# Optimization experiments

Hardware: AMD Instinct MI355X
Metric: run time of the kernel (lower is better)

Reference implementation:

```python
"""Two interleaved layers of a hybrid causal decoder trunk.

Layer i uses token mixer (i mod 2): layer 0 = MoBA block-sparse attention, layer 1 =
differential attention. Each layer has one pre-RMSNorm attention sub-layer. A single
combined input projection is partitioned into the self-mixer heads (3/4 of the mixing
width) and 4 memory cross-attention heads (1/4 of the width). The concatenated head
outputs go through one output projection. A pre-RMSNorm dense SwiGLU FFN follows.

Inputs:  x (BATCH, SEQ, D_MODEL) f32, mem (BATCH, 256, D_MODEL) f32,
         positions (BATCH, SEQ) int32, plus per-layer weights.
Output:  (BATCH, SEQ, D_MODEL).
"""
import math
import jax, jax.numpy as jnp
from jax import lax

D_MODEL = 4096
BATCH = 1
SEQ = 8192
DEPTH = 2

HEAD_DIM = 128
MIX_WIDTH = D_MODEL
MEM_WIDTH = MIX_WIDTH // 4
SELF_WIDTH = MIX_WIDTH - MEM_WIDTH
MOBA_HEADS = SELF_WIDTH // HEAD_DIM
DIFF_HEADS = SELF_WIDTH // (2 * HEAD_DIM)
MEM_HEADS = 4
MEM_HEAD_DIM = MEM_WIDTH // MEM_HEADS
MEM_LEN = 256
PROJ_WIDTH = 3 * SELF_WIDTH + MEM_WIDTH
ROT_DIM = HEAD_DIM // 4
ROPE_THETA = 500000.0
MOBA_BLOCK = 256
MOBA_TOPK = 3
MOBA_Q_CHUNK = 32
ATTN_Q_BLOCK = 128
_FF_RAW = (8 * D_MODEL + 2) // 3
D_FF = ((_FF_RAW + 255) // 256) * 256
N_DIFF = DEPTH // 2
NORM_EPS = 1e-6
SUBLN_EPS = 1e-5


f32 = jnp.float32


def _rms(x, g, eps=NORM_EPS):
    xf = x.astype(f32)
    y = xf * lax.rsqrt(jnp.mean(xf * xf, axis=-1, keepdims=True) + eps)
    return (y * g.astype(f32)).astype(x.dtype)


def _rope_tables(positions):
    inv = ROPE_THETA ** (-jnp.arange(0, ROT_DIM, 2, dtype=f32) / ROT_DIM)
    ang = positions.astype(f32)[..., None] * inv
    return jnp.cos(ang), jnp.sin(ang)


def _partial_rope(x, cos, sin):
    c = cos[:, :, None, :].astype(x.dtype)
    s = sin[:, :, None, :].astype(x.dtype)
    half = ROT_DIM // 2
    x1 = x[..., :half]
    x2 = x[..., half:ROT_DIM]
    return jnp.concatenate([x1 * c - x2 * s, x2 * c + x1 * s, x[..., ROT_DIM:]], axis=-1)


def _moba_attention(q, k, v):
    B, S, H, D = q.shape
    n_blk = -(-S // MOBA_BLOCK)
    pad = n_blk * MOBA_BLOCK - S
    n_sel = min(MOBA_TOPK, max(n_blk - 1, 1))
    scale = HEAD_DIM ** -0.5
    widths = ((0, 0), (0, pad), (0, 0), (0, 0))
    kb = jnp.pad(k, widths).reshape(B, n_blk, MOBA_BLOCK, H, D).transpose(0, 3, 1, 2, 4)
    vb = jnp.pad(v, widths).reshape(B, n_blk, MOBA_BLOCK, H, D).transpose(0, 3, 1, 2, 4)
    counts = jnp.clip(S - jnp.arange(n_blk) * MOBA_BLOCK, 1, MOBA_BLOCK).astype(f32)
    k_mean = (kb.astype(f32).sum(axis=3) / counts[None, None, :, None]).astype(q.dtype)
    n_chunk = S // MOBA_Q_CHUNK
    q_chunks = jnp.moveaxis(q.transpose(0, 2, 1, 3).reshape(B, H, n_chunk, MOBA_Q_CHUNK, D), 2, 0)
    b_idx = jnp.arange(B)[:, None, None, None]
    h_idx = jnp.arange(H)[None, :, None, None]
    blk_ids = jnp.arange(n_blk)

    def chunk(args):
        qc, c = args
        start = c * MOBA_Q_CHUNK
        b0 = start // MOBA_BLOCK
        t = start + jnp.arange(MOBA_Q_CHUNK)
        gate = jnp.einsum('bhqd,bhnd->bhqn', qc, k_mean).astype(f32)
        gate = jnp.where(blk_ids < b0, gate, -jnp.inf)
        _, sel = lax.top_k(gate, n_sel)
        valid = sel < b0
        k_sel = kb[b_idx, h_idx, sel]
        v_sel = vb[b_idx, h_idx, sel]
        s_sel = jnp.einsum('bhqd,bhqnkd->bhqnk', qc, k_sel).astype(f32) * scale
        s_sel = jnp.where(valid[..., None], s_sel, -jnp.inf).reshape(B, H, MOBA_Q_CHUNK, n_sel * MOBA_BLOCK)
        k_own = lax.dynamic_index_in_dim(kb, b0, axis=2, keepdims=False)
        v_own = lax.dynamic_index_in_dim(vb, b0, axis=2, keepdims=False)
        s_own = jnp.einsum('bhqd,bhkd->bhqk', qc, k_own).astype(f32) * scale
        key_pos = b0 * MOBA_BLOCK + jnp.arange(MOBA_BLOCK)
        s_own = jnp.where(key_pos[None, :] <= t[:, None], s_own, -jnp.inf)
        p = jax.nn.softmax(jnp.concatenate([s_sel, s_own], axis=-1), axis=-1).astype(v.dtype)
        p_sel = p[..., :n_sel * MOBA_BLOCK].reshape(B, H, MOBA_Q_CHUNK, n_sel, MOBA_BLOCK)
        p_own = p[..., n_sel * MOBA_BLOCK:]
        return (jnp.einsum('bhqnk,bhqnkd->bhqd', p_sel, v_sel)
                + jnp.einsum('bhqk,bhkd->bhqd', p_own, v_own))

    out = lax.map(chunk, (q_chunks, jnp.arange(n_chunk)))
    out = jnp.moveaxis(out, 0, 2).reshape(B, H, S, D).transpose(0, 2, 1, 3)
    return out.reshape(B, S, H * D)


def _diff_attention(q, k, v, lam):
    B, S, H, _, D = q.shape
    scale = D ** -0.5
    n_blk = S // ATTN_Q_BLOCK
    q_blocks = jnp.moveaxis(q.reshape(B, n_blk, ATTN_Q_BLOCK, H, 2, D), 1, 0)
    key_pos = jnp.arange(S)

    def block(args):
        qb, c = args
        t = c * ATTN_Q_BLOCK + jnp.arange(ATTN_Q_BLOCK)
        s = jnp.einsum('bqhcd,bkhcd->bhcqk', qb, k).astype(f32) * scale
        s = jnp.where(key_pos[None, :] <= t[:, None], s, -jnp.inf)
        p = jax.nn.softmax(s, axis=-1)
        a = p[:, :, 0] - lam * p[:, :, 1]
        return jnp.einsum('bhqk,bkhe->bqhe', a.astype(v.dtype), v)

    out = lax.map(block, (q_blocks, jnp.arange(n_blk)))
    return jnp.moveaxis(out, 0, 1).reshape(B, S, H, 2 * D)


def _mem_attention(qm, km, vm):
    B, S = qm.shape[:2]
    s = jnp.einsum('bqhd,bmhd->bhqm', qm, km).astype(f32) * (MEM_HEAD_DIM ** -0.5)
    p = jax.nn.softmax(s, axis=-1).astype(vm.dtype)
    return jnp.einsum('bhqm,bmhd->bqhd', p, vm).reshape(B, S, MEM_WIDTH)


def setup_inputs(seed: int = 0) -> dict:
    key = jax.random.key(seed)
    ks = jax.random.split(key, 24)

    def nrm(k, shape, scale):
        return jax.random.normal(k, shape, f32) * scale

    def gain(k, shape):
        return 1.0 + 0.02 * jax.random.normal(k, shape, f32)

    return {
        'x': nrm(ks[0], (BATCH, SEQ, D_MODEL), 1.0),
        'mem': nrm(ks[1], (BATCH, MEM_LEN, D_MODEL), 1.0),
        'positions': jnp.broadcast_to(jnp.arange(SEQ, dtype=jnp.int32)[None, :], (BATCH, SEQ)),
        'g_attn_norm': gain(ks[2], (DEPTH, D_MODEL)),
        'w_in': nrm(ks[3], (DEPTH, D_MODEL, PROJ_WIDTH), D_MODEL ** -0.5),
        'w_out': nrm(ks[4], (DEPTH, MIX_WIDTH, D_MODEL), MIX_WIDTH ** -0.5),
        'g_qnorm': gain(ks[5], (DEPTH, HEAD_DIM)),
        'g_knorm': gain(ks[6], (DEPTH, HEAD_DIM)),
        'g_mem_qnorm': gain(ks[7], (DEPTH, MEM_HEAD_DIM)),
        'g_mem_knorm': gain(ks[8], (DEPTH, MEM_HEAD_DIM)),
        'g_mem_norm': gain(ks[9], (D_MODEL,)),
        'w_mem_kv': nrm(ks[10], (D_MODEL, 2 * MEM_WIDTH), D_MODEL ** -0.5),
        'lambda_q1': nrm(ks[11], (N_DIFF, HEAD_DIM), 0.1),
        'lambda_k1': nrm(ks[12], (N_DIFF, HEAD_DIM), 0.1),
        'lambda_q2': nrm(ks[13], (N_DIFF, HEAD_DIM), 0.1),
        'lambda_k2': nrm(ks[14], (N_DIFF, HEAD_DIM), 0.1),
        'g_subln': gain(ks[15], (N_DIFF, 2 * HEAD_DIM)),
        'g_ffn_norm': gain(ks[16], (DEPTH, D_MODEL)),
        'w_gate': nrm(ks[17], (DEPTH, D_MODEL, D_FF), D_MODEL ** -0.5),
        'w_up': nrm(ks[18], (DEPTH, D_MODEL, D_FF), D_MODEL ** -0.5),
        'w_down': nrm(ks[19], (DEPTH, D_FF, D_MODEL), D_FF ** -0.5),
    }


def reference(x, mem, positions, g_attn_norm, w_in, w_out, g_qnorm, g_knorm,
              g_mem_qnorm, g_mem_knorm, g_mem_norm, w_mem_kv, lambda_q1, lambda_k1,
              lambda_q2, lambda_k2, g_subln, g_ffn_norm, w_gate, w_up, w_down):
    B, S, _ = x.shape
    M = mem.shape[1]
    cos, sin = _rope_tables(positions)
    mkv = _rms(mem, g_mem_norm) @ w_mem_kv
    mk_raw = mkv[..., :MEM_WIDTH].reshape(B, M, MEM_HEADS, MEM_HEAD_DIM)
    mv = mkv[..., MEM_WIDTH:].reshape(B, M, MEM_HEADS, MEM_HEAD_DIM)

    for i in range(DEPTH):
        h = _rms(x, g_attn_norm[i])
        proj = h @ w_in[i]
        qs = proj[..., :SELF_WIDTH]
        ks_ = proj[..., SELF_WIDTH:2 * SELF_WIDTH]
        vs = proj[..., 2 * SELF_WIDTH:3 * SELF_WIDTH]
        qm = proj[..., 3 * SELF_WIDTH:]
        if i % 2 == 0:
            q = _partial_rope(_rms(qs.reshape(B, S, MOBA_HEADS, HEAD_DIM), g_qnorm[i]), cos, sin)
            k = _partial_rope(_rms(ks_.reshape(B, S, MOBA_HEADS, HEAD_DIM), g_knorm[i]), cos, sin)
            v = vs.reshape(B, S, MOBA_HEADS, HEAD_DIM)
            self_out = _moba_attention(q, k, v)
        else:
            j = i // 2
            q = _partial_rope(_rms(qs.reshape(B, S, 2 * DIFF_HEADS, HEAD_DIM), g_qnorm[i]), cos, sin)
            k = _partial_rope(_rms(ks_.reshape(B, S, 2 * DIFF_HEADS, HEAD_DIM), g_knorm[i]), cos, sin)
            q = q.reshape(B, S, DIFF_HEADS, 2, HEAD_DIM)
            k = k.reshape(B, S, DIFF_HEADS, 2, HEAD_DIM)
            v = vs.reshape(B, S, DIFF_HEADS, 2 * HEAD_DIM)
            lam_init = 0.8 - 0.6 * math.exp(-0.3 * i)
            lam = (jnp.exp(jnp.sum(lambda_q1[j].astype(f32) * lambda_k1[j].astype(f32)))
                   - jnp.exp(jnp.sum(lambda_q2[j].astype(f32) * lambda_k2[j].astype(f32)))
                   + lam_init)
            o = _diff_attention(q, k, v, lam)
            o = _rms(o, g_subln[j], SUBLN_EPS) * (1.0 - lam_init)
            self_out = o.reshape(B, S, SELF_WIDTH)
        qmh = _rms(qm.reshape(B, S, MEM_HEADS, MEM_HEAD_DIM), g_mem_qnorm[i])
        kmh = _rms(mk_raw, g_mem_knorm[i])
        mem_out = _mem_attention(qmh, kmh, mv)
        x = x + jnp.concatenate([self_out, mem_out], axis=-1) @ w_out[i]
        f = _rms(x, g_ffn_norm[i])
        x = x + (jax.nn.silu(f @ w_gate[i]) * (f @ w_up[i])) @ w_down[i]
    return x
```

## Files before the change

### kernel.hip

```cpp
#include <hip/hip_runtime.h>
#include <cstdio>
#include <cstdint>

#ifndef MK_ONE_LAUNCH
#define MK_ONE_LAUNCH 1
#endif

constexpr int SEQ = 8192, DM = 4096, PW = 10240, SELF_W = 3072, MEM_W = 1024, DFF = 11008, NGU = 2 * DFF, MEML = 256, HD = 128;
constexpr int NHEAD = 24;
constexpr int NBLK = SEQ / 256;
constexpr int OPW = 48 * HD;
constexpr float NORM_EPS = 1e-6f, SUBLN_EPS = 1e-5f;
constexpr float LAM_INIT = 0.35550906759096934f;

enum { IN_X = 0, IN_MEM, IN_POS, IN_GATTN, IN_WIN, IN_WOUT, IN_GQ, IN_GK, IN_GMQ, IN_GMK, IN_GMEM, IN_WMEMKV, IN_LQ1, IN_LK1, IN_LQ2, IN_LK2, IN_GSUB, IN_GFFN, IN_WGATE, IN_WUP, IN_WDOWN, N_IN };

constexpr size_t MiB = 1u << 20;
constexpr size_t SZ_WIN = (size_t)PW * DM * 2, SZ_WOUT = (size_t)DM * DM * 2, SZ_WGU = (size_t)NGU * DM * 2, SZ_WDN = (size_t)DM * DFF * 2;
constexpr size_t WS_CTL = 0, CTL_ZERO_BYTES = 64 * 1024;
constexpr size_t WS_WIN = 1 * MiB;
constexpr size_t WS_WOUT = WS_WIN + 2 * SZ_WIN;
constexpr size_t WS_WGU = WS_WOUT + 2 * SZ_WOUT;
constexpr size_t WS_WDN = WS_WGU + 2 * SZ_WGU;
constexpr size_t WS_XB = WS_WDN + 2 * SZ_WDN;
constexpr size_t WS_PROJ = WS_XB + (size_t)SEQ * DM * 2;
constexpr size_t WS_ATT = WS_PROJ + (size_t)SEQ * PW * 2;
constexpr size_t WS_HID = WS_ATT + (size_t)SEQ * OPW * 2;
constexpr size_t WS_OP = WS_HID + (size_t)SEQ * DFF * 2;
constexpr size_t WS_PM = WS_OP + (size_t)SEQ * OPW * 2;
constexpr size_t WS_SSA = WS_PM + (size_t)SEQ * MEM_W * 2;
constexpr size_t WS_SSB = WS_SSA + 1 * MiB;
constexpr size_t WS_CS = WS_SSB + 1 * MiB;
constexpr size_t WS_MKV = WS_CS + 1 * MiB;
constexpr size_t WS_KMN = WS_MKV + 2 * MiB;
constexpr size_t WS_VT = WS_KMN + 1 * MiB;
constexpr size_t WS_KSUM = WS_VT + 1 * MiB;
constexpr size_t WS_SEL = WS_KSUM + 2 * MiB;
constexpr size_t WS_PS = WS_SEL + 1 * MiB;
constexpr size_t WS_END = WS_PS + 1 * MiB;
constexpr int CW_TMO = 0, CW_BAR = 4096;

constexpr int RING_BYTES = 131072;
constexpr int EXCH_OFF = RING_BYTES;
constexpr int MISC_OFF = EXCH_OFF + 4096;
constexpr int LDS_BYTES = 147456;
static_assert(MISC_OFF + 256 <= LDS_BYTES, "LDS map");

#define GAS __attribute__((address_space(1)))
#define LAS __attribute__((address_space(3)))
typedef unsigned short bf16;
typedef unsigned v4u __attribute__((ext_vector_type(4)));
typedef unsigned v2u __attribute__((ext_vector_type(2)));
typedef float f32x4 __attribute__((ext_vector_type(4)));
typedef float f32x2 __attribute__((ext_vector_type(2)));
typedef float f32x16 __attribute__((ext_vector_type(16)));
typedef short bf16x8 __attribute__((ext_vector_type(8)));
typedef short s16x4 __attribute__((ext_vector_type(4)));
typedef GAS unsigned gu32;
#define RLX_AGENT __ATOMIC_RELAXED, __HIP_MEMORY_SCOPE_AGENT
#define LDS_WAIT() asm volatile("s_waitcnt lgkmcnt(0)" ::: "memory")
#define VM_WAIT() asm volatile("s_waitcnt vmcnt(0)" ::: "memory")

__device__ __forceinline__ unsigned cvt_pk_bf16(float lo, float hi) { unsigned r; asm volatile("v_cvt_pk_bf16_f32 %0, %1, %2" : "=v"(r) : "v"(lo), "v"(hi)); return r; }
__device__ __forceinline__ float bf_lo(unsigned w) { return __uint_as_float(w << 16); }
__device__ __forceinline__ float bf_hi(unsigned w) { return __uint_as_float(w & 0xffff0000u); }
__device__ __forceinline__ float wave_sum(float v) {
#pragma unroll
    for (int o = 1; o < 64; o <<= 1) v += __shfl_xor(v, o);
    return v;
}

namespace pg8 {
// ... 53 lines not shown
#pragma unroll
        for (int ai = 0; ai < 2; ++ai)
#pragma unroll
            for (int m = 0; m < 4; ++m) { const int row = row0 + ai * HALF + m * 16; const float rs = row_rstd(ss, row, inv_d, eps);
                const f32x4 g0 = acc[ai][0][m][0] * rs, g1 = acc[ai][0][m][1] * rs, u0 = acc[ai][1][m][0] * rs, u1 = acc[ai][1][m][1] * rs;
                u32x4 w; w.x = cvt_pk_bf16(silu_mul(g0[0], u0[0]), silu_mul(g0[1], u0[1])); w.y = cvt_pk_bf16(silu_mul(g0[2], u0[2]), silu_mul(g0[3], u0[3]));
                w.z = cvt_pk_bf16(silu_mul(g1[0], u1[0]), silu_mul(g1[1], u1[1])); w.w = cvt_pk_bf16(silu_mul(g1[2], u1[2]), silu_mul(g1[3], u1[3]));
                *(u32x4*)(O + (size_t)row * ldc + col0) = w; }
    }
};
template <bool STATS> struct EpiRes {
    static constexpr bool PERM = true, AFTER_DRAIN = false;
    const float* base; float* out; bf16_t* xb; float* ss; int ldc; PG8_LAS float* exch;
    __device__ __forceinline__ void operator()(const f32x4 (&acc)[2][2][4][2], const Unit& u, int wr, int wc, int fr, int fq) const {
        const int row0 = u.pm * BM + wr * 64 + fr, col0 = u.pn * BM + wc * 32 + 8 * fq;
#pragma unroll
        for (int ai = 0; ai < 2; ++ai)
#pragma unroll
            for (int m = 0; m < 4; ++m) { const int row = row0 + ai * HALF + m * 16; const size_t off = (size_t)row * ldc + col0; float q = 0.f;
#pragma unroll
                for (int bj = 0; bj < 2; ++bj) { const f32x4 b0 = *(const f32x4*)(base + off + bj * HALF), b1 = *(const f32x4*)(base + off + bj * HALF + 4);
                    const f32x4 o0 = b0 + acc[ai][bj][m][0], o1 = b1 + acc[ai][bj][m][1];
                    *(f32x4*)(out + off + bj * HALF) = o0; *(f32x4*)(out + off + bj * HALF + 4) = o1;
                    if (STATS) { q += (o0[0] * o0[0] + o0[1] * o0[1]) + (o0[2] * o0[2] + o0[3] * o0[3]) + (o1[0] * o1[0] + o1[1] * o1[1]) + (o1[2] * o1[2] + o1[3] * o1[3]);
                        u32x4 w; w.x = cvt_pk_bf16(o0[0], o0[1]); w.y = cvt_pk_bf16(o0[2], o0[3]); w.z = cvt_pk_bf16(o1[0], o1[1]); w.w = cvt_pk_bf16(o1[2], o1[3]);
                        *(u32x4*)(xb + off + bj * HALF) = w; } }
                if (STATS) { q += __shfl_xor(q, 16); q += __shfl_xor(q, 32); if (fq == 0) exch[(ai * HALF + wr * 64 + m * 16 + fr) * 4 + wc] = q; }
                asm volatile("" ::: "memory"); }
        if (STATS) {
            asm volatile("s_waitcnt lgkmcnt(0)" ::: "memory"); __builtin_amdgcn_s_barrier(); asm volatile("" ::: "memory");
            const int t = threadIdx.x;
            if (t < 256) { const f32x4 p = *(const PG8_LAS f32x4*)(exch + t * 4); ss[(size_t)(u.pm * BM + t) * 16 + u.pn] = (p[0] + p[1]) + (p[2] + p[3]); }
        }
    }
};
struct EpiMemS {
    static constexpr bool PERM = true, AFTER_DRAIN = false;
    bf16_t* P; float* ps;
    __device__ __forceinline__ void operator()(const f32x4 (&acc)[2][2][4][2], const Unit& u, int wr, int wc, int fr, int fq) const {
        const int row0 = u.pm * BM + wr * 64 + fr, col0 = u.pn * BM + wc * 32 + 8 * fq; constexpr float C = 0.0625f * 1.4426950408889634f;
#pragma unroll
        for (int ai = 0; ai < 2; ++ai)
#pragma unroll
            for (int m = 0; m < 4; ++m) { const int row = row0 + ai * HALF + m * 16;
#pragma unroll
                for (int bj = 0; bj < 2; ++bj) { const f32x4 a0 = acc[ai][bj][m][0], a1 = acc[ai][bj][m][1];
                    u32x4 w; w.x = cvt_pk_bf16(__builtin_amdgcn_exp2f(a0[0] * C), __builtin_amdgcn_exp2f(a0[1] * C)); w.y = cvt_pk_bf16(__builtin_amdgcn_exp2f(a0[2] * C), __builtin_amdgcn_exp2f(a0[3] * C));
                    w.z = cvt_pk_bf16(__builtin_amdgcn_exp2f(a1[0] * C), __builtin_amdgcn_exp2f(a1[1] * C)); w.w = cvt_pk_bf16(__builtin_amdgcn_exp2f(a1[2] * C), __builtin_amdgcn_exp2f(a1[3] * C));
                    *(u32x4*)(P + (size_t)row * MEM_W + col0 + bj * HALF) = w;
                    float q = ((bf_lo(w.x) + bf_hi(w.x)) + (bf_lo(w.y) + bf_hi(w.y))) + ((bf_lo(w.z) + bf_hi(w.z)) + (bf_lo(w.w) + bf_hi(w.w)));
                    q += __shfl_xor(q, 16); q += __shfl_xor(q, 32);
                    if (fq == 0) ps[((size_t)row * 4 + u.pn) * 8 + bj * 4 + wc] = q; } }
    }
};
struct EpiMemO {
    static constexpr bool PERM = true, AFTER_DRAIN = false;
    bf16_t* O; const float* ps;
    __device__ __forceinline__ void operator()(const f32x4 (&acc)[2][2][4][2], const Unit& u, int wr, int wc, int fr, int fq) const {
        const int row0 = u.pm * BM + wr * 64 + fr, col0 = SELF_W + u.pn * BM + wc * 32 + 8 * fq;
#pragma unroll
        for (int ai = 0; ai < 2; ++ai)
#pragma unroll
            for (int m = 0; m < 4; ++m) { const int row = row0 + ai * HALF + m * 16;
                const f32x4* lp = (const f32x4*)(ps + ((size_t)row * 4 + u.pn) * 8); const f32x4 la = lp[0], lb = lp[1];
                const float rl = 1.0f / (((la[0] + la[1]) + (la[2] + la[3])) + ((lb[0] + lb[1]) + (lb[2] + lb[3])));
#pragma unroll
// ... 308 lines not shown
        if ((++sp & 255u) == 0u) { if (xb_ld(&bar[XB_TMO])) break; if (sp > XB_SPIN_CAP) { atomicAdd(&bar[XB_TMO], 1u); break; } }
    }
    nloc = mine > 0u ? mine : 1u; nx = cnt > 0u ? cnt : 1u;
}
__device__ __forceinline__ void xcd_barrier(const XcdBarrier& b) {
    asm volatile("s_waitcnt vmcnt(0)" ::: "memory");
    __syncthreads();
    if (threadIdx.x == 0) {
        unsigned* bar = b.bar;
        __builtin_amdgcn_s_waitcnt(0);
        unsigned nloc = b.st[0], nx = b.st[1];
        if (nloc == 0u) { xcd_barrier_complete(bar, b.x, nloc, nx); b.st[0] = nloc; b.st[1] = nx; }
        const unsigned old = xb_add(&bar[XB_XSUB(b.x)], 1u);
        const unsigned gen = old / nloc;
        if (old + 1u == (gen + 1u) * nloc) {
            __builtin_amdgcn_fence(__ATOMIC_RELEASE, "agent");
            asm volatile("s_waitcnt vmcnt(0)" ::: "memory");
            const unsigned og = xb_add(&bar[XB_TOP], 1u);
            const unsigned tg = og / nx;
            if (og + 1u == (tg + 1u) * nx) xb_add(&bar[XB_TOPGEN], 1u);
            else XB_SPIN(xb_ld(&bar[XB_TOPGEN]) == tg, bar);
            __builtin_amdgcn_fence(__ATOMIC_ACQUIRE, "agent");
            xb_add(&bar[XB_XGEN(b.x)], 1u);
            asm volatile("s_waitcnt vmcnt(0)" ::: "memory");
        } else {
            XB_SPIN(xb_ld(&bar[XB_XGEN(b.x)]) == gen, bar);
            __builtin_amdgcn_fence(__ATOMIC_ACQUIRE, "agent");
            asm volatile("s_waitcnt vmcnt(0)" ::: "memory");
        }
    }
    __syncthreads();
}

constexpr int NWAVES = 8;
struct Args { const void* in[N_IN]; float* out; unsigned char* ws; int ph_lo, ph_hi; };
static_assert(sizeof(Args) == (N_IN + 2) * 8 + 8, "Args has no padding");

struct Frame {
    LAS unsigned char* lds; char* ldsg; unsigned char* ws; int tid, lane, wave, vcu, G;
};
__device__ __forceinline__ Frame phase_frame(const Frame& F0) {
    Frame F = F0; int t = threadIdx.x; asm volatile("" : "+v"(t)); size_t z = 0; asm volatile("" : "+s"(z));
    F.tid = t; F.lane = t & 63; F.wave = __builtin_amdgcn_readfirstlane(t >> 6); F.ws = F0.ws + z; return F;
}

__device__ __forceinline__ void p0_transpose_item(const float* W, const float* gk, int K, int N, bf16* WT, int rowmode, LAS float* scr, int item, int lane) {
    const int nblk = N / 32, kb = item / nblk, nb = item - kb * nblk, k0 = 64 * kb, n0 = 32 * nb;
#pragma unroll 8
    for (int i = 0; i < 32; ++i) { const int kk = 2 * i + (lane >> 5); float w = W[(size_t)(k0 + kk) * N + n0 + (lane & 31)]; if (gk) w *= gk[k0 + kk]; scr[kk * 33 + (lane & 31)] = w; }
    LDS_WAIT(); asm volatile("" ::: "memory");
    const int c = lane & 7;
    const int rbase = rowmode == 0 ? n0 : ((n0 >> 7) * 256 + (n0 & 127) + (rowmode == 2 ? 128 : 0));
#pragma unroll
    for (int j = 0; j < 4; ++j) { const int n = (lane >> 3) + 8 * j; const LAS float* s = scr + (8 * c) * 33 + n;
        v4u o; o.x = cvt_pk_bf16(s[0 * 33], s[1 * 33]); o.y = cvt_pk_bf16(s[2 * 33], s[3 * 33]); o.z = cvt_pk_bf16(s[4 * 33], s[5 * 33]); o.w = cvt_pk_bf16(s[6 * 33], s[7 * 33]);
        *(GAS v4u*)(WT + (size_t)(rbase + n) * K + k0 + 8 * c) = o; }
    LDS_WAIT(); asm volatile("" ::: "memory");
}

__device__ __forceinline__ void p0_prologue(const Frame& F0, const Args& a) {
    const Frame F = phase_frame(F0);
    LAS float* scr = (LAS float*)(F.lds + F.wave * 16384);
    const int gw = F.vcu * NWAVES + F.wave, NGW = F.G * NWAVES;
    constexpr int I_IN = (DM / 64) * (PW / 32), I_OUT = (DM / 64) * (DM / 32), I_G = (DM / 64) * (DFF / 32), I_D = (DFF / 64) * (DM / 32);
    constexpr int I_LAYER = I_IN + I_OUT + 2 * I_G + I_D;
    for (int it = gw; it < 2 * I_LAYER; it += NGW) {
        const int l = it >= I_LAYER ? 1 : 0; int r = it - l * I_LAYER;
        if (r < I_IN) { p0_transpose_item((const float*)a.in[IN_WIN] + (size_t)l * DM * PW, (const float*)a.in[IN_GATTN] + l * DM, DM, PW, (bf16*)(F.ws + WS_WIN + l * SZ_WIN), 0, scr, r, F.lane); continue; } r -= I_IN;
        if (r < I_OUT) { p0_transpose_item((const float*)a.in[IN_WOUT] + (size_t)l * DM * DM, nullptr, DM, DM, (bf16*)(F.ws + WS_WOUT + l * SZ_WOUT), 0, scr, r, F.lane); continue; } r -= I_OUT;
        if (r < I_G) { p0_transpose_item((const float*)a.in[IN_WGATE] + (size_t)l * DM * DFF, (const float*)a.in[IN_GFFN] + l * DM, DM, DFF, (bf16*)(F.ws + WS_WGU + l * SZ_WGU), 1, scr, r, F.lane); continue; } r -= I_G;
        if (r < I_G) { p0_transpose_item((const float*)a.in[IN_WUP] + (size_t)l * DM * DFF, (const float*)a.in[IN_GFFN] + l * DM, DM, DFF, (bf16*)(F.ws + WS_WGU + l * SZ_WGU), 2, scr, r, F.lane); continue; } r -= I_G;
        p0_transpose_item((const float*)a.in[IN_WDOWN] + (size_t)l * DFF * DM, nullptr, DFF, DM, (bf16*)(F.ws + WS_WDN + l * SZ_WDN), 0, scr, r, F.lane);
    }
    { const float* x = (const float*)a.in[IN_X]; bf16* xb = (bf16*)(F.ws + WS_XB); float* ssb = (float*)(F.ws + WS_SSB);
      for (int m = gw; m < SEQ; m += NGW) {
          const GAS f32x4* xr = (const GAS f32x4*)(x + (size_t)m * DM) + F.lane; GAS v2u* o8 = (GAS v2u*)(xb + (size_t)m * DM) + F.lane; float s = 0.f;
#pragma unroll 4
          for (int j = 0; j < 16; ++j) { const f32x4 v = xr[64 * j]; s += (v[0] * v[0] + v[1] * v[1]) + (v[2] * v[2] + v[3] * v[3]); v2u w; w.x = cvt_pk_bf16(v[0], v[1]); w.y = cvt_pk_bf16(v[2], v[3]); o8[64 * j] = w; }
          s = wave_sum(s);
          if (F.lane < 16) ssb[(size_t)m * 16 + F.lane] = F.lane == 0 ? s : 0.f; } }
    { const int* pos = (const int*)a.in[IN_POS]; float* cs = (float*)(F.ws + WS_CS);
      const float INV[16] = {1.000000000e+00f, 4.403665960e-01f, 1.939227432e-01f, 8.539710194e-02f, 3.760603070e-02f, 1.656043902e-02f, 7.292664610e-03f, 3.211445874e-03f,
                             1.414213562e-03f, 6.227723788e-04f, 2.742481884e-04f, 1.207697351e-04f, 5.318296098e-05f, 2.341999971e-05f, 1.031338616e-05f, 4.541670478e-06f};
      for (int idx = F.vcu * 512 + F.tid; idx < SEQ * 16; idx += F.G * 512) {
          const int row = idx >> 4, i = idx & 15; float inv = INV[0];
#pragma unroll
          for (int k = 1; k < 16; ++k) inv = (i == k) ? INV[k] : inv;
          const float angf = (float)pos[row] * inv; const double ang = (double)angf;
          const double qd = __builtin_rint(ang * 0.63661977236758134308); const int qi = (int)qd;
          double r = __builtin_fma(-qd, 1.57079632679489655800e+00, ang); r = __builtin_fma(-qd, 6.12323399573676603587e-17, r);
          const double r2 = r * r;
          double sp = -2.5052108385441718775e-08; sp = sp * r2 + 2.7557319223985890653e-06; sp = sp * r2 - 1.9841269841269841253e-04; sp = sp * r2 + 8.3333333333333332177e-03; sp = sp * r2 - 1.6666666666666665741e-01;
          const double sn = r + r * r2 * sp;
          double cp = 2.0876756987868098979e-09; cp = cp * r2 - 2.7557319223985888276e-07; cp = cp * r2 + 2.4801587301587301566e-05; cp = cp * r2 - 1.3888888888888889419e-03; cp = cp * r2 + 4.1666666666666664354e-02; cp = cp * r2 - 0.5;
          const double cn = 1.0 + r2 * cp;
          const int q4 = qi & 3;
          const double c = (q4 == 0) ? cn : (q4 == 1) ? -sn : (q4 == 2) ? -cn : sn;
          const double s = (q4 == 0) ? sn : (q4 == 1) ? cn : (q4 == 2) ? -sn : -cn;
          cs[(size_t)row * 32 + i] = (float)c; cs[(size_t)row * 32 + 16 + i] = (float)s; } }
    { const float* mem = (const float*)a.in[IN_MEM]; const float* gm = (const float*)a.in[IN_GMEM]; const float* W = (const float*)a.in[IN_WMEMKV]; float* mkv = (float*)(F.ws + WS_MKV);
      LAS float* am = (LAS float*)(F.lds);
      LAS float* rsd = (LAS float*)(F.lds + 8192);
      for (int it = F.vcu; it < (MEML / 16) * (2 * MEM_W / 128); it += F.G) {
          const int mb = it / (2 * MEM_W / 128), nb = it - mb * (2 * MEM_W / 128), m0 = mb * 16, n0 = nb * 128;
          __syncthreads();
          for (int rr = F.wave; rr < 16; rr += NWAVES) { const GAS f32x4* xr = (const GAS f32x4*)(mem + (size_t)(m0 + rr) * DM) + F.lane; float s = 0.f;
              for (int j = 0; j < 16; ++j) { const f32x4 v = xr[64 * j]; s += (v[0] * v[0] + v[1] * v[1]) + (v[2] * v[2] + v[3] * v[3]); }
              s = wave_sum(s); if (F.lane == 0) rsd[rr] = __builtin_amdgcn_rsqf(s * (1.0f / DM) + NORM_EPS); }
          const int n = F.tid & 127, mg = F.tid >> 7;
          f32x4 acc = {0.f, 0.f, 0.f, 0.f};
          for (int k0 = 0; k0 < DM; k0 += 64) {
              __syncthreads();
              { const int kk = F.tid & 63, r0 = F.tid >> 6;
                const float gg = gm[k0 + kk];
                am[kk * 16 + r0] = mem[(size_t)(m0 + r0) * DM + k0 + kk] * gg; am[kk * 16 + r0 + 8] = mem[(size_t)(m0 + r0 + 8) * DM + k0 + kk] * gg; }
              __syncthreads();
#pragma unroll 8
              for (int kk = 0; kk < 64; ++kk) { const float w = W[(size_t)(k0 + kk) * (2 * MEM_W) + n0 + n]; const f32x4 av = *(const LAS f32x4*)(am + kk * 16 + mg * 4); acc += av * w; }
          }
#pragma unroll
          for (int i = 0; i < 4; ++i) mkv[(size_t)(m0 + mg * 4 + i) * (2 * MEM_W) + n0 + n] = acc[i] * rsd[mg * 4 + i];
      }
      __syncthreads(); }
}

__device__ __forceinline__ void norm_phase(const Frame& F0, const Args& a, int layer) {
    const Frame F = phase_frame(F0);
    bf16* proj = (bf16*)(F.ws + WS_PROJ); const float* cs = (const float*)(F.ws + WS_CS); float* ksum = (float*)(F.ws + WS_KSUM);
    const bool moba = (layer == 0);
    LAS float* red = (LAS float*)F.lds;
    const int l15 = F.lane & 15;
    for (int it = F.vcu; it < 128 * 14; it += F.G) {
        const int cg = it % 14, rb = it / 14;
        const bool is_q = cg < 6, is_k = cg >= 6 && cg < 12, is_m = cg >= 12;
        const int colbase = is_q ? 512 * cg : is_k ? SELF_W + 512 * (cg - 6) : 3 * SELF_W + 512 * (cg - 12);
        float g8[8];
        { const float* gp = is_q ? (const float*)a.in[IN_GQ] + layer * HD : (const float*)a.in[IN_GK] + layer * HD;
#pragma unroll
          for (int j = 0; j < 8; ++j) g8[j] = is_m ? 1.0f : gp[l15 * 8 + j]; }
        float ks8[8];
#pragma unroll
        for (int j = 0; j < 8; ++j) ks8[j] = 0.f;
        for (int i = 0; i < 8; ++i) {
            const int row = rb * 64 + F.wave * 8 + i;
            GAS v4u* p = (GAS v4u*)(proj + (size_t)row * PW + colbase + F.lane * 8);
            const v4u w = *p; float y[8];
            y[0] = bf_lo(w.x); y[1] = bf_hi(w.x); y[2] = bf_lo(w.y); y[3] = bf_hi(w.y); y[4] = bf_lo(w.z); y[5] = bf_hi(w.z); y[6] = bf_lo(w.w); y[7] = bf_hi(w.w);
            float s = 0.f;
#pragma unroll
            for (int j = 0; j < 8; ++j) s += y[j] * y[j];
            s += __shfl_xor(s, 1); s += __shfl_xor(s, 2); s += __shfl_xor(s, 4); s += __shfl_xor(s, 8);
            float rs;
            if (is_m) { s += __shfl_xor(s, 16); rs = __builtin_amdgcn_rsqf(s * (1.0f / 256.0f) + NORM_EPS); }
            else rs = __builtin_amdgcn_rsqf(s * (1.0f / 128.0f) + NORM_EPS);
#pragma unroll
            for (int j = 0; j < 8; ++j) y[j] = y[j] * rs * g8[j];
            if (!is_m) {
                const int ci = (l15 & 1) * 8;
                const f32x4 c0 = *(const f32x4*)(cs + (size_t)row * 32 + ci), c1 = *(const f32x4*)(cs + (size_t)row * 32 + ci + 4);
                const f32x4 s0 = *(const f32x4*)(cs + (size_t)row * 32 + 16 + ci), s1 = *(const f32x4*)(cs + (size_t)row * 32 + 16 + ci + 4);
                const float cc[8] = {c0[0], c0[1], c0[2], c0[3], c1[0], c1[1], c1[2], c1[3]}, sn[8] = {s0[0], s0[1], s0[2], s0[3], s1[0], s1[1], s1[2], s1[3]};
#pragma unroll
                for (int j = 0; j < 8; ++j) { const float other = __shfl_xor(y[j], 2);
                    const float r1 = y[j] * cc[j] - other * sn[j], r2 = y[j] * cc[j] + other * sn[j];
                    y[j] = (l15 < 2) ? r1 : (l15 < 4) ? r2 : y[j]; }
            }
            v4u o; o.x = cvt_pk_bf16(y[0], y[1]); o.y = cvt_pk_bf16(y[2], y[3]); o.z = cvt_pk_bf16(y[4], y[5]); o.w = cvt_pk_bf16(y[6], y[7]);
            *p = o;
#pragma unroll
            for (int j = 0; j < 8; ++j) ks8[j] += y[j];
        }
        if (moba && is_k) {
            __syncthreads();
#pragma unroll
            for (int j = 0; j < 8; ++j) red[F.wave * 512 + F.lane * 8 + j] = ks8[j];
            __syncthreads();
            float t = 0.f;
#pragma unroll
            for (int w = 0; w < 8; ++w) t += red[w * 512 + F.tid];
            const int head = 4 * (cg - 6) + (F.tid >> 7), dim = F.tid & 127, blk = rb >> 2, sub = rb & 3;
            ksum[((size_t)(head * NBLK + blk) * 4 + sub) * HD + dim] = t;
        }
    }
    { const float* mkv = (const float*)(F.ws + WS_MKV); bf16* kmn = (bf16*)(F.ws + WS_KMN); bf16* vt = (bf16*)(F.ws + WS_VT);
      const float* gk = (const float*)a.in[IN_GMK] + layer * 256; const float* gq = (const float*)a.in[IN_GMQ] + layer * 256;
      const int gw = F.vcu * NWAVES + F.wave, NGW = F.G * NWAVES;
      for (int t = gw; t < 4 * MEML; t += NGW) { const int h = t >> 8, key = t & 255;
          const f32x4 v = *(const f32x4*)(mkv + (size_t)key * 2048 + h * 256 + F.lane * 4);
          float s = (v[0] * v[0] + v[1] * v[1]) + (v[2] * v[2] + v[3] * v[3]); s = wave_sum(s);
          const float rs = __builtin_amdgcn_rsqf(s * (1.0f / 256.0f) + NORM_EPS);
          const f32x4 g1 = *(const f32x4*)(gk + F.lane * 4), g2 = *(const f32x4*)(gq + F.lane * 4);
          v2u o; o.x = cvt_pk_bf16(v[0] * rs * g1[0] * g2[0], v[1] * rs * g1[1] * g2[1]); o.y = cvt_pk_bf16(v[2] * rs * g1[2] * g2[2], v[3] * rs * g1[3] * g2[3]);
          *(v2u*)(kmn + (size_t)t * 256 + F.lane * 4) = o; }
      for (int idx = F.vcu * 512 + F.tid; idx < 4 * 256 * 256; idx += F.G * 512) { const int hd = idx >> 8, key = idx & 255;
          const float v = mkv[(size_t)key * 2048 + 1024 + hd]; vt[idx] = (bf16)(cvt_pk_bf16(v, 0.f) & 0xffffu); } }
}

__device__ __forceinline__ void gate_phase(const Frame& F0) {
    const Frame F = phase_frame(F0);
    const bf16* proj = (const bf16*)(F.ws + WS_PROJ); const float* ksum = (const float*)(F.ws + WS_KSUM); unsigned* sel = (unsigned*)(F.ws + WS_SEL);
    LAS float* km = (LAS float*)F.lds;
    for (int it = F.vcu; it < NHEAD * NBLK; it += F.G) {
        const int h = it / NBLK, b0 = it % NBLK;
        __syncthreads();
        for (int e = F.tid; e < b0 * HD; e += 512) { const int blk = e >> 7, dim = e & 127; const float* kp = ksum + ((size_t)(h * NBLK + blk) * 4) * HD + dim;
            km[e] = ((kp[0] + kp[HD]) + (kp[2 * HD] + kp[3 * HD])) * (1.0f / 256.0f); }
        __syncthreads();
        if (F.tid < 256) {
            const int row = b0 * 256 + F.tid;
            const v4u* qp = (const v4u*)(proj + (size_t)row * PW + h * HD);
            v4u q[16];
#pragma unroll
            for (int j = 0; j < 16; ++j) q[j] = qp[j];
            float v1 = -__builtin_inff(), v2 = v1, v3 = v1; int i1 = 32, i2 = 32, i3 = 32;
            for (int blk = 0; blk < b0; ++blk) {
                const LAS f32x4* kr = (const LAS f32x4*)(km + blk * HD); float g0 = 0.f, g1 = 0.f;
// ... 58 lines not shown
    for (int row = gw; row < SEQ; row += NGW) {
        for (int h = 0; h < 12; ++h) {
            const int e = F.lane >> 5, d = (F.lane & 31) * 4;
            const v2u w0 = *(const v2u*)(op + (size_t)row * OPW + ((h * 2 + 0) * 2 + e) * HD + d), w1 = *(const v2u*)(op + (size_t)row * OPW + ((h * 2 + 1) * 2 + e) * HD + d);
            float o[4] = {bf_lo(w0.x) - lam * bf_lo(w1.x), bf_hi(w0.x) - lam * bf_hi(w1.x), bf_lo(w0.y) - lam * bf_lo(w1.y), bf_hi(w0.y) - lam * bf_hi(w1.y)};
            float s = (o[0] * o[0] + o[1] * o[1]) + (o[2] * o[2] + o[3] * o[3]); s = wave_sum(s);
            const float rs = __builtin_amdgcn_rsqf(s * (1.0f / 256.0f) + SUBLN_EPS) * (1.0f - LAM_INIT);
            v2u r; r.x = cvt_pk_bf16(o[0] * rs * gs[0], o[1] * rs * gs[1]); r.y = cvt_pk_bf16(o[2] * rs * gs[2], o[3] * rs * gs[3]);
            *(v2u*)(att_o + (size_t)row * OPW + h * 256 + F.lane * 4) = r;
        }
    }
}

constexpr int N_PHASES = 1 + 2 * 8;
__global__ void __launch_bounds__(NWAVES * 64, 2) hybrid_fwd(Args args) {
    extern __shared__ __attribute__((aligned(16))) unsigned char lds[];
    Frame F;
    F.lds = (LAS unsigned char*)lds; F.ldsg = (char*)lds; F.ws = args.ws;
    F.tid = threadIdx.x; F.lane = F.tid & 63; F.wave = __builtin_amdgcn_readfirstlane(F.tid >> 6);
    F.G = gridDim.x; { const int bx = blockIdx.x; F.vcu = (F.G % 8 == 0) ? (bx % 8) * (F.G / 8) + bx / 8 : bx; }
    volatile LAS unsigned* MISC = (volatile LAS unsigned*)(F.lds + MISC_OFF);
    for (int u = F.tid; u < 64; u += NWAVES * 64) MISC[u] = 0u;
    __syncthreads();
    const int lo = args.ph_lo, hi = args.ph_hi;
    const bool one = (hi - lo) > 1;
    gu32* ctl = (gu32*)(args.ws + WS_CTL);
    XcdBarrier bar; bar.bar = (unsigned*)(ctl + CW_BAR); bar.x = 0; bar.st = nullptr;
    if (one) bar = xcd_barrier_post((unsigned*)(ctl + CW_BAR), MISC + 8);
#ifndef PH_MASK
#define PH_MASK 0xffff
#endif
#define IN(k) (lo <= (k) && (k) < hi)
#define EN(b) ((PH_MASK >> (b)) & 1)
#define SEAM(k) do { if (IN(k) && IN((k) + 1)) { XcdBarrier b2_ = bar; size_t bz_ = 0; asm volatile("" : "+s"(bz_)); b2_.bar = bar.bar + bz_; xcd_barrier(b2_); } } while (0)
    float* xout = args.out;
    PG8_LAS float* exch = (PG8_LAS float*)(F.lds + EXCH_OFF);
#define WSP(T, off) ((T*)(wsl + (off)))
#define WS_LOCAL() size_t wz_ = 0; asm volatile("" : "+s"(wz_)); unsigned char* wsl = args.ws + wz_

    if (EN(0) && IN(0)) { p0_prologue(F, args); }
    SEAM(0);
#pragma unroll 1
    for (int l = 0; l < 2; ++l) {
        const int pb = 1 + 8 * l;
        if (EN(1) && IN(pb + 0)) {
            WS_LOCAL();
            pg8::Gemm g{WSP(bf16, WS_XB), WSP(const bf16, WS_WIN + l * SZ_WIN), SEQ, PW, DM, DM, DM, 0}; pg8::StaticOrder S; S.init(SEQ, PW, F.G, (int)blockIdx.x);
            pg8::EpiProj E{WSP(bf16, WS_PROJ), PW, WSP(float, WS_SSB), 1.0f / DM, NORM_EPS};
            pg8::gemm_phase<pg8::EpiProj, pg8::StaticOrder>(F.lds, g, S, E);
        }
        SEAM(pb + 0);
        if (EN(2) && IN(pb + 1)) { norm_phase(F, args, l); }
        SEAM(pb + 1);
        if (EN(3) && IN(pb + 2)) { if (l == 0) gate_phase(F); }
        SEAM(pb + 2);
        if (IN(pb + 3)) {
            if (EN(4)) { WS_LOCAL();
              pg8::Gemm g{WSP(bf16, WS_PROJ) + 3 * SELF_W, WSP(const bf16, WS_KMN), SEQ, MEM_W, 256, PW, 256, 256}; pg8::StaticOrder S; S.init(SEQ, MEM_W, F.G, (int)blockIdx.x);
              pg8::EpiMemS E{WSP(bf16, WS_PM), WSP(float, WS_PS)};
              pg8::gemm_phase<pg8::EpiMemS, pg8::StaticOrder>(F.lds, g, S, E); }
            __syncthreads();
            if (EN(5)) attn_phase(F, l);
        }
        SEAM(pb + 3);
        if (IN(pb + 4)) {
            if (EN(6)) { WS_LOCAL();
              pg8::Gemm g{WSP(bf16, WS_PM), WSP(const bf16, WS_VT), SEQ, MEM_W, 256, MEM_W, 256, 256}; pg8::StaticOrder S; S.init(SEQ, MEM_W, F.G, (int)blockIdx.x);
              pg8::EpiMemO E{WSP(bf16, WS_ATT), WSP(float, WS_PS)};
              pg8::gemm_phase<pg8::EpiMemO, pg8::StaticOrder>(F.lds, g, S, E); }
            if (EN(7) && l == 1) diff_combine_phase(F, args);
        }
        SEAM(pb + 4);
        if (EN(8) && IN(pb + 5)) {
            WS_LOCAL();
            pg8::Gemm g{WSP(bf16, WS_ATT), WSP(const bf16, WS_WOUT + l * SZ_WOUT), SEQ, DM, DM, OPW, DM, 0}; pg8::StaticOrder S; S.init(SEQ, DM, F.G, (int)blockIdx.x);
            pg8::EpiRes<true> E{l == 0 ? (const float*)args.in[IN_X] : xout, xout, WSP(bf16, WS_XB), WSP(float, WS_SSA), DM, exch};
            pg8::gemm_phase<pg8::EpiRes<true>, pg8::StaticOrder>(F.lds, g, S, E);
        }
        SEAM(pb + 5);
        if (EN(9) && IN(pb + 6)) {
            WS_LOCAL();
            pg8::Gemm g{WSP(bf16, WS_XB), WSP(const bf16, WS_WGU + l * SZ_WGU), SEQ, NGU, DM, DM, DM, 0}; pg8::StaticOrder S; S.init(SEQ, NGU, F.G, (int)blockIdx.x);
            pg8::EpiGU E{WSP(bf16, WS_HID), DFF, WSP(float, WS_SSA), 1.0f / DM, NORM_EPS};
            pg8::gemm_phase<pg8::EpiGU, pg8::StaticOrder>(F.lds, g, S, E);
        }
        SEAM(pb + 6);
        if (EN(10) && IN(pb + 7)) {
            WS_LOCAL();
            pg8::Gemm g{WSP(bf16, WS_HID), WSP(const bf16, WS_WDN + l * SZ_WDN), SEQ, DM, DFF, DFF, DFF, 0}; pg8::StaticOrder S; S.init(SEQ, DM, F.G, (int)blockIdx.x);
            pg8::EpiRes<true> E{xout, xout, WSP(bf16, WS_XB), WSP(float, WS_SSB), DM, exch};
            pg8::gemm_phase<pg8::EpiRes<true>, pg8::StaticOrder>(F.lds, g, S, E);
        }
        SEAM(pb + 7);
    }
#undef IN
#undef SEAM
}

extern "C" void kernel_launch(void* const* d_in, const int* in_sizes, int n_in, void* d_out, int out_size, void* d_ws, size_t ws_size, hipStream_t stream) {
    static int grid = 0;
    if (grid == 0) {
        if (n_in != N_IN || in_sizes[0] != SEQ * DM || out_size != SEQ * DM || ws_size < WS_END) {
            fprintf(stderr, "kernel_launch: unexpected shapes (n_in %d, in0 %d, out %d, ws %zu < %zu); nothing launched\n", n_in, n_in > 0 ? in_sizes[0] : -1, out_size, ws_size, (size_t)WS_END); grid = -1; return; }
        int dev = 0, cus = 0, per_cu = 0;
        if (hipGetDevice(&dev) != hipSuccess || hipDeviceGetAttribute(&cus, hipDeviceAttributeMultiprocessorCount, dev) != hipSuccess) { grid = -1; return; }
        if (hipFuncSetAttribute((const void*)hybrid_fwd, hipFuncAttributeMaxDynamicSharedMemorySize, LDS_BYTES) != hipSuccess) { fprintf(stderr, "kernel_launch: hipFuncSetAttribute failed\n"); grid = -1; return; }
        if (hipOccupancyMaxActiveBlocksPerMultiprocessor(&per_cu, (const void*)hybrid_fwd, NWAVES * 64, LDS_BYTES) != hipSuccess || per_cu < 1)
            fprintf(stderr, "kernel_launch: note: occupancy query reports %d workgroups per CU\n", per_cu);
        (void)hipGetLastError();
        grid = cus;
        if (grid != 256) fprintf(stderr, "kernel_launch: %d CUs; the attention phase is dealt for 256\n", grid);
    }
    if (grid < 0) return;
    if (hipMemsetAsync((char*)d_ws + WS_CTL, 0, CTL_ZERO_BYTES, stream) != hipSuccess) return;
    Args a{};
    for (int i = 0; i < N_IN; ++i) a.in[i] = d_in[i];
    a.out = (float*)d_out; a.ws = (unsigned char*)d_ws;
#if MK_ONE_LAUNCH
    a.ph_lo = 0; a.ph_hi = N_PHASES;
    hipLaunchKernelGGL(hybrid_fwd, dim3(grid), dim3(NWAVES * 64), LDS_BYTES, stream, a);
#else
    for (int p = 0; p < N_PHASES; ++p) {
        if (p == 1 + 8 + 2) continue;
        a.ph_lo = p; a.ph_hi = p + 1;
        hipLaunchKernelGGL(hybrid_fwd, dim3(grid), dim3(NWAVES * 64), LDS_BYTES, stream, a);
    }
#endif
}
```

Baseline: 8.353 ms.

## Move memory K/V projection to the MFMA GEMM and vectorize weight transposes

The scalar fp32 mem K/V projection in the prologue is replaced. The prologue now writes gain-scaled bf16 mem rows plus per-row rsqrt factors. A bf16 MFMA GEMM then runs inside the layer-0 norm phase, and norm_phase keeps the first 8 CUs free for that GEMM. Memory-head prep moves to the next phase. The weight transpose now handles 64x64 tiles with vector loads and XOR-swizzled LDS, and most layer seams use a slimmed barrier. This cuts prologue cost but lowers the mem K/V projection to bf16 precision and adds extra workspace.

```diff
diff --git a/kernel.hip b/kernel.hip
--- a/kernel.hip
+++ b/kernel.hip
@@ -37,7 +37,10 @@
 constexpr size_t WS_KSUM = WS_VT + 1 * MiB;
 constexpr size_t WS_SEL = WS_KSUM + 2 * MiB;
 constexpr size_t WS_PS = WS_SEL + 1 * MiB;
-constexpr size_t WS_END = WS_PS + 1 * MiB;
+constexpr size_t WS_WMK = WS_PS + 1 * MiB;
+constexpr size_t WS_MEMB = WS_WMK + (size_t)2 * MEM_W * DM * 2;
+constexpr size_t WS_RSM = WS_MEMB + (size_t)MEML * DM * 2;
+constexpr size_t WS_END = WS_RSM + 1 * MiB;
 constexpr int CW_TMO = 0, CW_BAR = 4096;
 
 constexpr int RING_BYTES = 131072;
@@ -157,6 +160,19 @@
             const int t = threadIdx.x;
             if (t < 256) { const f32x4 p = *(const PG8_LAS f32x4*)(exch + t * 4); ss[(size_t)(u.pm * BM + t) * 16 + u.pn] = (p[0] + p[1]) + (p[2] + p[3]); }
         }
+    }
+};
+struct EpiMKV {
+    static constexpr bool PERM = true, AFTER_DRAIN = false;
+    float* O; int ldc; const float* rs;
+    __device__ __forceinline__ void operator()(const f32x4 (&acc)[2][2][4][2], const Unit& u, int wr, int wc, int fr, int fq) const {
+        const int row0 = u.pm * BM + wr * 64 + fr, col0 = u.pn * BM + wc * 32 + 8 * fq;
+#pragma unroll
+        for (int ai = 0; ai < 2; ++ai)
+#pragma unroll
+            for (int m = 0; m < 4; ++m) { const int row = row0 + ai * HALF + m * 16; const float r = rs[row]; float* rowp = O + (size_t)row * ldc + col0;
+#pragma unroll
+                for (int bj = 0; bj < 2; ++bj) { *(f32x4*)(rowp + bj * HALF) = acc[ai][bj][m][0] * r; *(f32x4*)(rowp + bj * HALF + 4) = acc[ai][bj][m][1] * r; } }
     }
 };
 struct EpiMemS {
@@ -531,6 +547,35 @@
     __syncthreads();
 }
 
+__device__ __forceinline__ void xcd_barrier_slim(const XcdBarrier& b) {
+    asm volatile("s_waitcnt vmcnt(0)" ::: "memory");
+    __syncthreads();
+    if (threadIdx.x == 0) {
+        unsigned* bar = b.bar;
+        __builtin_amdgcn_s_waitcnt(0);
+        unsigned nloc = b.st[0], nx = b.st[1];
+        if (nloc == 0u || nx == 0u) { atomicAdd(&bar[XB_TMO], 1u); nloc = 1u; nx = 1u; }
+        const unsigned old = xb_add(&bar[XB_XSUB(b.x)], 1u);
+        const unsigned gen = old / nloc;
+        if (old + 1u == (gen + 1u) * nloc) {
+            __builtin_amdgcn_fence(__ATOMIC_RELEASE, "agent");
+            asm volatile("s_waitcnt vmcnt(0)" ::: "memory");
+            const unsigned og = xb_add(&bar[XB_TOP], 1u);
+            const unsigned tg = og / nx;
+            if (og + 1u == (tg + 1u) * nx) xb_add(&bar[XB_TOPGEN], 1u);
+            else XB_SPIN(xb_ld(&bar[XB_TOPGEN]) == tg, bar);
+            __builtin_amdgcn_fence(__ATOMIC_ACQUIRE, "agent");
+            xb_add(&bar[XB_XGEN(b.x)], 1u);
+            asm volatile("s_waitcnt vmcnt(0)" ::: "memory");
+        } else {
+            XB_SPIN(xb_ld(&bar[XB_XGEN(b.x)]) == gen, bar);
+            __builtin_amdgcn_fence(__ATOMIC_ACQUIRE, "agent");
+            asm volatile("s_waitcnt vmcnt(0)" ::: "memory");
+        }
+    }
+    __syncthreads();
+}
+
 constexpr int NWAVES = 8;
 struct Args { const void* in[N_IN]; float* out; unsigned char* ws; int ph_lo, ph_hi; };
 static_assert(sizeof(Args) == (N_IN + 2) * 8 + 8, "Args has no padding");
@@ -544,15 +589,20 @@
 }
 
 __device__ __forceinline__ void p0_transpose_item(const float* W, const float* gk, int K, int N, bf16* WT, int rowmode, LAS float* scr, int item, int lane) {
-    const int nblk = N / 32, kb = item / nblk, nb = item - kb * nblk, k0 = 64 * kb, n0 = 32 * nb;
-#pragma unroll 8
-    for (int i = 0; i < 32; ++i) { const int kk = 2 * i + (lane >> 5); float w = W[(size_t)(k0 + kk) * N + n0 + (lane & 31)]; if (gk) w *= gk[k0 + kk]; scr[kk * 33 + (lane & 31)] = w; }
+    const int nblk = N / 64, kb = item / nblk, nb = item - kb * nblk, k0 = 64 * kb, n0 = 64 * nb;
+    const int kk4 = lane >> 4, nq = lane & 15;
+    f32x4 v[16];
+#pragma unroll
+    for (int i = 0; i < 16; ++i) v[i] = *(const GAS f32x4*)(W + (size_t)(k0 + 4 * i + kk4) * N + n0 + 4 * nq);
+#pragma unroll
+    for (int i = 0; i < 16; ++i) { const int k = 4 * i + kk4; f32x4 w = v[i]; if (gk) w = w * gk[k0 + k];
+        *(LAS f32x4*)(scr + k * 64 + ((4 * nq) ^ (k & 0x38))) = w; }
     LDS_WAIT(); asm volatile("" ::: "memory");
-    const int c = lane & 7;
+    const int r = lane >> 3, c = lane & 7;
     const int rbase = rowmode == 0 ? n0 : ((n0 >> 7) * 256 + (n0 & 127) + (rowmode == 2 ? 128 : 0));
 #pragma unroll
-    for (int j = 0; j < 4; ++j) { const int n = (lane >> 3) + 8 * j; const LAS float* s = scr + (8 * c) * 33 + n;
-        v4u o; o.x = cvt_pk_bf16(s[0 * 33], s[1 * 33]); o.y = cvt_pk_bf16(s[2 * 33], s[3 * 33]); o.z = cvt_pk_bf16(s[4 * 33], s[5 * 33]); o.w = cvt_pk_bf16(s[6 * 33], s[7 * 33]);
+    for (int i = 0; i < 8; ++i) { const int n = 8 * i + r; const LAS float* sp = scr + (8 * c) * 64 + (n ^ (8 * c));
+        v4u o; o.x = cvt_pk_bf16(sp[0 * 64], sp[1 * 64]); o.y = cvt_pk_bf16(sp[2 * 64], sp[3 * 64]); o.z = cvt_pk_bf16(sp[4 * 64], sp[5 * 64]); o.w = cvt_pk_bf16(sp[6 * 64], sp[7 * 64]);
         *(GAS v4u*)(WT + (size_t)(rbase + n) * K + k0 + 8 * c) = o; }
     LDS_WAIT(); asm volatile("" ::: "memory");
 }
@@ -561,9 +611,10 @@
     const Frame F = phase_frame(F0);
     LAS float* scr = (LAS float*)(F.lds + F.wave * 16384);
     const int gw = F.vcu * NWAVES + F.wave, NGW = F.G * NWAVES;
-    constexpr int I_IN = (DM / 64) * (PW / 32), I_OUT = (DM / 64) * (DM / 32), I_G = (DM / 64) * (DFF / 32), I_D = (DFF / 64) * (DM / 32);
+    constexpr int I_IN = (DM / 64) * (PW / 64), I_OUT = (DM / 64) * (DM / 64), I_G = (DM / 64) * (DFF / 64), I_D = (DFF / 64) * (DM / 64), I_MK = (DM / 64) * (2 * MEM_W / 64);
     constexpr int I_LAYER = I_IN + I_OUT + 2 * I_G + I_D;
-    for (int it = gw; it < 2 * I_LAYER; it += NGW) {
+    for (int it = gw; it < 2 * I_LAYER + I_MK; it += NGW) {
+        if (it >= 2 * I_LAYER) { p0_transpose_item((const float*)a.in[IN_WMEMKV], nullptr, DM, 2 * MEM_W, (bf16*)(F.ws + WS_WMK), 0, scr, it - 2 * I_LAYER, F.lane); continue; }
         const int l = it >= I_LAYER ? 1 : 0; int r = it - l * I_LAYER;
         if (r < I_IN) { p0_transpose_item((const float*)a.in[IN_WIN] + (size_t)l * DM * PW, (const float*)a.in[IN_GATTN] + l * DM, DM, PW, (bf16*)(F.ws + WS_WIN + l * SZ_WIN), 0, scr, r, F.lane); continue; } r -= I_IN;
         if (r < I_OUT) { p0_transpose_item((const float*)a.in[IN_WOUT] + (size_t)l * DM * DM, nullptr, DM, DM, (bf16*)(F.ws + WS_WOUT + l * SZ_WOUT), 0, scr, r, F.lane); continue; } r -= I_OUT;
@@ -597,39 +648,25 @@
           const double c = (q4 == 0) ? cn : (q4 == 1) ? -sn : (q4 == 2) ? -cn : sn;
           const double s = (q4 == 0) ? sn : (q4 == 1) ? cn : (q4 == 2) ? -sn : -cn;
           cs[(size_t)row * 32 + i] = (float)c; cs[(size_t)row * 32 + 16 + i] = (float)s; } }
-    { const float* mem = (const float*)a.in[IN_MEM]; const float* gm = (const float*)a.in[IN_GMEM]; const float* W = (const float*)a.in[IN_WMEMKV]; float* mkv = (float*)(F.ws + WS_MKV);
-      LAS float* am = (LAS float*)(F.lds);
-      LAS float* rsd = (LAS float*)(F.lds + 8192);
-      for (int it = F.vcu; it < (MEML / 16) * (2 * MEM_W / 128); it += F.G) {
-          const int mb = it / (2 * MEM_W / 128), nb = it - mb * (2 * MEM_W / 128), m0 = mb * 16, n0 = nb * 128;
-          __syncthreads();
-          for (int rr = F.wave; rr < 16; rr += NWAVES) { const GAS f32x4* xr = (const GAS f32x4*)(mem + (size_t)(m0 + rr) * DM) + F.lane; float s = 0.f;
-              for (int j = 0; j < 16; ++j) { const f32x4 v = xr[64 * j]; s += (v[0] * v[0] + v[1] * v[1]) + (v[2] * v[2] + v[3] * v[3]); }
-              s = wave_sum(s); if (F.lane == 0) rsd[rr] = __builtin_amdgcn_rsqf(s * (1.0f / DM) + NORM_EPS); }
-          const int n = F.tid & 127, mg = F.tid >> 7;
-          f32x4 acc = {0.f, 0.f, 0.f, 0.f};
-          for (int k0 = 0; k0 < DM; k0 += 64) {
-              __syncthreads();
-              { const int kk = F.tid & 63, r0 = F.tid >> 6;
-                const float gg = gm[k0 + kk];
-                am[kk * 16 + r0] = mem[(size_t)(m0 + r0) * DM + k0 + kk] * gg; am[kk * 16 + r0 + 8] = mem[(size_t)(m0 + r0 + 8) * DM + k0 + kk] * gg; }
-              __syncthreads();
-#pragma unroll 8
-              for (int kk = 0; kk < 64; ++kk) { const float w = W[(size_t)(k0 + kk) * (2 * MEM_W) + n0 + n]; const f32x4 av = *(const LAS f32x4*)(am + kk * 16 + mg * 4); acc += av * w; }
-          }
-#pragma unroll
-          for (int i = 0; i < 4; ++i) mkv[(size_t)(m0 + mg * 4 + i) * (2 * MEM_W) + n0 + n] = acc[i] * rsd[mg * 4 + i];
-      }
-      __syncthreads(); }
-}
-
-__device__ __forceinline__ void norm_phase(const Frame& F0, const Args& a, int layer) {
+    { const float* mem = (const float*)a.in[IN_MEM]; const float* gm = (const float*)a.in[IN_GMEM]; bf16* mb = (bf16*)(F.ws + WS_MEMB); float* rsm = (float*)(F.ws + WS_RSM);
+      for (int m = gw; m < MEML; m += NGW) {
+          const GAS f32x4* xr = (const GAS f32x4*)(mem + (size_t)m * DM) + F.lane; const GAS f32x4* gr = (const GAS f32x4*)gm + F.lane; GAS v2u* o8 = (GAS v2u*)(mb + (size_t)m * DM) + F.lane; float s = 0.f;
+#pragma unroll 4
+          for (int j = 0; j < 16; ++j) { const f32x4 v = xr[64 * j]; const f32x4 g = gr[64 * j]; s += (v[0] * v[0] + v[1] * v[1]) + (v[2] * v[2] + v[3] * v[3]);
+              v2u w; w.x = cvt_pk_bf16(v[0] * g[0], v[1] * g[1]); w.y = cvt_pk_bf16(v[2] * g[2], v[3] * g[3]); o8[64 * j] = w; }
+          s = wave_sum(s);
+          if (F.lane == 0) rsm[m] = __builtin_amdgcn_rsqf(s * (1.0f / DM) + NORM_EPS); } }
+}
+
+__device__ __forceinline__ void norm_phase(const Frame& F0, const Args& a, int layer, bool skip8) {
     const Frame F = phase_frame(F0);
     bf16* proj = (bf16*)(F.ws + WS_PROJ); const float* cs = (const float*)(F.ws + WS_CS); float* ksum = (float*)(F.ws + WS_KSUM);
     const bool moba = (layer == 0);
     LAS float* red = (LAS float*)F.lds;
     const int l15 = F.lane & 15;
-    for (int it = F.vcu; it < 128 * 14; it += F.G) {
+    const int first = skip8 ? 8 : 0;
+    if (F.vcu >= first)
+    for (int it = F.vcu - first; it < 128 * 14; it += F.G - first) {
         const int cg = it % 14, rb = it / 14;
         const bool is_q = cg < 6, is_k = cg >= 6 && cg < 12, is_m = cg >= 12;
         const int colbase = is_q ? 512 * cg : is_k ? SELF_W + 512 * (cg - 6) : 3 * SELF_W + 512 * (cg - 12);
@@ -681,6 +718,9 @@
             ksum[((size_t)(head * NBLK + blk) * 4 + sub) * HD + dim] = t;
         }
     }
+}
+__device__ __forceinline__ void memprep_phase(const Frame& F0, const Args& a, int layer) {
+    const Frame F = phase_frame(F0);
     { const float* mkv = (const float*)(F.ws + WS_MKV); bf16* kmn = (bf16*)(F.ws + WS_KMN); bf16* vt = (bf16*)(F.ws + WS_VT);
       const float* gk = (const float*)a.in[IN_GMK] + layer * 256; const float* gq = (const float*)a.in[IN_GMQ] + layer * 256;
       const int gw = F.vcu * NWAVES + F.wave, NGW = F.G * NWAVES;
@@ -805,14 +845,15 @@
 #endif
 #define IN(k) (lo <= (k) && (k) < hi)
 #define EN(b) ((PH_MASK >> (b)) & 1)
-#define SEAM(k) do { if (IN(k) && IN((k) + 1)) { XcdBarrier b2_ = bar; size_t bz_ = 0; asm volatile("" : "+s"(bz_)); b2_.bar = bar.bar + bz_; xcd_barrier(b2_); } } while (0)
+#define SEAM0(k) do { if (IN(k) && IN((k) + 1)) { XcdBarrier b2_ = bar; size_t bz_ = 0; asm volatile("" : "+s"(bz_)); b2_.bar = bar.bar + bz_; xcd_barrier(b2_); } } while (0)
+#define SEAM(k) do { if (IN(k) && IN((k) + 1)) { XcdBarrier b2_ = bar; size_t bz_ = 0; asm volatile("" : "+s"(bz_)); b2_.bar = bar.bar + bz_; xcd_barrier_slim(b2_); } } while (0)
     float* xout = args.out;
     PG8_LAS float* exch = (PG8_LAS float*)(F.lds + EXCH_OFF);
 #define WSP(T, off) ((T*)(wsl + (off)))
 #define WS_LOCAL() size_t wz_ = 0; asm volatile("" : "+s"(wz_)); unsigned char* wsl = args.ws + wz_
 
     if (EN(0) && IN(0)) { p0_prologue(F, args); }
-    SEAM(0);
+    SEAM0(0);
 #pragma unroll 1
     for (int l = 0; l < 2; ++l) {
         const int pb = 1 + 8 * l;
@@ -823,9 +864,18 @@
             pg8::gemm_phase<pg8::EpiProj, pg8::StaticOrder>(F.lds, g, S, E);
         }
         SEAM(pb + 0);
-        if (EN(2) && IN(pb + 1)) { norm_phase(F, args, l); }
+        if (EN(2) && IN(pb + 1)) {
+            if (l == 0) {
+                WS_LOCAL();
+                pg8::Gemm g{WSP(bf16, WS_MEMB), WSP(const bf16, WS_WMK), MEML, 2 * MEM_W, DM, DM, DM, 0}; pg8::StaticOrder S; S.init(MEML, 2 * MEM_W, F.G, F.vcu);
+                pg8::EpiMKV E{WSP(float, WS_MKV), 2 * MEM_W, WSP(const float, WS_RSM)};
+                pg8::gemm_phase<pg8::EpiMKV, pg8::StaticOrder>(F.lds, g, S, E);
+                __syncthreads();
+            }
+            norm_phase(F, args, l, l == 0 && F.G > 16);
+        }
         SEAM(pb + 1);
-        if (EN(3) && IN(pb + 2)) { if (l == 0) gate_phase(F); }
+        if (EN(3) && IN(pb + 2)) { memprep_phase(F, args, l); if (l == 0) gate_phase(F); }
         SEAM(pb + 2);
         if (IN(pb + 3)) {
             if (EN(4)) { WS_LOCAL();
@@ -868,6 +918,7 @@
     }
 #undef IN
 #undef SEAM
+#undef SEAM0
 }
 
 extern "C" void kernel_launch(void* const* d_in, const int* in_sizes, int n_in, void* d_out, int out_size, void* d_ws, size_t ws_size, hipStream_t stream) {
```

Result: faster. 7.522 ms (-10.0%).
